# Kernel optimization log

Hardware: AMD Instinct MI355X
Metric: run time of the kernel (lower is better)

The kernel has to match this reference:

```python
import math
import jax
import jax.numpy as jnp
from jax import lax
import numpy as np

D_MODEL = 1024
BATCH = 32
SEQ = 256
DEPTH = 2
DEC_BATCH = 4
DEC_SEQ = 1024

F32 = jnp.float32
GRID_W = 64
EPS = 1e-6
GN_EPS = 1e-5
S5_WIDTH = D_MODEL // 2
S5_GROUP_CH = 16
S5_GROUPS = S5_WIDTH // S5_GROUP_CH
S5_STATE = 64
RET_WIDTH = D_MODEL // 2
RET_HEADS = 4
RET_DK = RET_WIDTH // RET_HEADS
RET_DV = RET_WIDTH // RET_HEADS
RET_CHUNK = 128
ROPE_BASE = 10000.0
HY_WIDTH = D_MODEL // 2
HY_ORDER = 2
HY_BANDS = 16
HY_EMB = 1 + 2 * HY_BANDS
HY_HIDDEN = 64
HY_DECAY_MIN = -math.log(1e-2) / 1.5
HY_DECAY_MAX = -math.log(1e-2) / 0.3
N_BRANCH = 3
IN_COLS = S5_WIDTH + 4 * RET_WIDTH + 3 * HY_WIDTH + N_BRANCH * D_MODEL
D_FF = 256 * (-(-8 * D_MODEL // (3 * 256)))


def _rms_norm(x, g):
    xf = x.astype(F32)
    y = xf * lax.rsqrt(jnp.mean(xf * xf, axis=-1, keepdims=True) + EPS)
    return (y * g.astype(F32)).astype(x.dtype)


def _head_norm(x):
    xc = x - jnp.mean(x, axis=-1, keepdims=True)
    return xc * lax.rsqrt(jnp.mean(xc * xc, axis=-1, keepdims=True) + GN_EPS)


def _diag_scan(lam_bar, bu, h0):
    if h0 is not None:
        bu = bu.at[:, 0].add(lam_bar * h0)
    a = jnp.broadcast_to(lam_bar, bu.shape)

    def combine(left, right):
        a_l, b_l = left
        a_r, b_r = right
        return a_l * a_r, a_r * b_l + b_r

    _, h = lax.associative_scan(combine, (a, bu), axis=1)
    return h


def _s5(u, lp, h0):
    bsz, L, _ = u.shape
    uf = u.astype(F32).reshape(bsz, L, S5_GROUPS, S5_GROUP_CH)
    lam = lax.complex(lp['s5_lam_re'].astype(F32), lp['s5_lam_im'].astype(F32))
    dt = jnp.exp(lp['s5_log_dt'].astype(F32))[..., None]
    lam_bar = jnp.exp(lam * dt)
    b = lax.complex(lp['s5_b_re'].astype(F32), lp['s5_b_im'].astype(F32))
    b_bar = ((lam_bar - 1.0) / lam)[..., None] * b
    c = lax.complex(lp['s5_c_re'].astype(F32), lp['s5_c_im'].astype(F32))
    bu = jnp.einsum('blgc,rgpc->rblgp', uf, b_bar)
    h_f = _diag_scan(lam_bar[0], bu[0], None if h0 is None else h0[:, 0])
    h_b = jnp.flip(_diag_scan(lam_bar[1], jnp.flip(bu[1], axis=1), None if h0 is None else h0[:, 1]), axis=1)
    y = jnp.real(jnp.einsum('blgp,gcp->blgc', h_f, c[0]) + jnp.einsum('blgp,gcp->blgc', h_b, c[1]))
    y = y.reshape(bsz, L, S5_WIDTH) + lp['s5_d'].astype(F32) * u.astype(F32)
    final = jnp.stack([h_f[:, -1], h_b[:, 0]], axis=1)
    return y.astype(u.dtype), final


def _rope_2d(x):
    L, dk = x.shape[1], x.shape[-1]
    n_rows = L // GRID_W
    rows = jnp.repeat(jnp.arange(n_rows, dtype=F32), GRID_W)
    cols = jnp.tile(jnp.arange(GRID_W, dtype=F32), n_rows)
    half = dk // 2
    n_freq = half // 2
    inv = ROPE_BASE ** (-jnp.arange(n_freq, dtype=F32) / n_freq)
    ang = jnp.concatenate([rows[:, None] * inv, cols[:, None] * inv], axis=-1)
    cos = jnp.cos(ang)[None, :, None, :]
    sin = jnp.sin(ang)[None, :, None, :]
    x1, x2 = x[..., :half], x[..., half:]
    return jnp.concatenate([x1 * cos - x2 * sin, x1 * sin + x2 * cos], axis=-1)


def _retention_dir(q, k, v, log_g, inclusive, s0=None, q0=None):
    bsz, L, H, dk = q.shape
    dv = v.shape[-1]
    n = L // RET_CHUNK
    qc = q.reshape(bsz, n, RET_CHUNK, H, dk)
    kc = k.reshape(bsz, n, RET_CHUNK, H, dk)
    vc = v.reshape(bsz, n, RET_CHUNK, H, dv)
    pos = jnp.arange(RET_CHUNK, dtype=F32)
    diff = pos[:, None] - pos[None, :]
    mask = (diff >= 0) if inclusive else (diff > 0)
    decay = jnp.where(mask[None], jnp.exp(log_g[:, None, None] * jnp.maximum(diff, 0.0)[None]), 0.0)
    scores = jnp.einsum('bnihd,bnjhd->bnhij', qc, kc) * decay
    intra = jnp.einsum('bnhij,bnjhe->bnihe', scores, vc)
    k_decay = jnp.exp(log_g[:, None] * (RET_CHUNK - 1.0 - pos)[None])
    kv = jnp.einsum('bnjhd,hj,bnjhe->nbhde', kc, k_decay, vc)
    chunk_decay = jnp.exp(log_g * RET_CHUNK)[:, None, None]

    def step(s, kv_n):
        return chunk_decay * s + kv_n, s

    s_final, s_prev = lax.scan(step, jnp.zeros((bsz, H, dk, dv), F32), kv)
    q_decay = jnp.exp(log_g[:, None] * (pos + 1.0)[None])
    cross = jnp.einsum('bnihd,nbhde,hi->bnihe', qc, s_prev, q_decay)
    out = (intra + cross).reshape(bsz, L, H, dv)
    if s0 is not None:
        t = jnp.arange(L, dtype=F32) + (1.0 if inclusive else 0.0)
        out = out + jnp.einsum('blhd,bhde,hl->blhe', q0, s0, jnp.exp(log_g[:, None] * t[None]))
    return out, s_final


def _flip_seq(a):
    return jnp.flip(a, axis=1)


def _retention_bidir(q, k, v, log_g, q_ctx=None, s0=None):
    fwd, s_f = _retention_dir(q, k, v, log_g[0], True,
                              None if s0 is None else s0[:, 0], q_ctx)
    bwd, s_b = _retention_dir(_flip_seq(q), _flip_seq(k), _flip_seq(v), log_g[1], False,
                              None if s0 is None else s0[:, 1],
                              None if q_ctx is None else _flip_seq(q_ctx))
    return fwd + _flip_seq(bwd), jnp.stack([s_f, s_b], axis=1)


def _short_conv(x, w, b):
    L = x.shape[1]
    xp = jnp.pad(x, ((0, 0), (1, 1), (0, 0)))
    return xp[:, :L] * w[0] + xp[:, 1:L + 1] * w[1] + xp[:, 2:] * w[2] + b


def _hyena_filter_spectra(L, lp):
    t = jnp.arange(L, dtype=F32)
    t_norm = t / L
    bands = jnp.linspace(1e-4, HY_BANDS - 1, HY_BANDS, dtype=F32)
    ang = (2.0 * math.pi / L) * t[:, None] * bands[None, :]
    z = jnp.concatenate([t_norm[:, None], jnp.cos(ang), -jnp.sin(ang)], axis=-1)
    freq = lp['hy_freq'].astype(F32)
    hid = jnp.sin(freq[0] * (z @ lp['hy_w1'].astype(F32) + lp['hy_b1'].astype(F32)))
    hid = jnp.sin(freq[1] * (hid @ lp['hy_w2'].astype(F32) + lp['hy_b2'].astype(F32)))
    filt = (hid @ lp['hy_w3'].astype(F32)).reshape(L, 2, HY_ORDER, HY_WIDTH)
    rate = jnp.linspace(HY_DECAY_MIN, HY_DECAY_MAX, HY_WIDTH, dtype=F32)
    filt = filt * jnp.exp(-t_norm[:, None, None, None] * rate)
    fwd, bwd = filt[:, 0], filt[:, 1]
    kern = jnp.concatenate([fwd, jnp.zeros((1, HY_ORDER, HY_WIDTH), F32), bwd[:0:-1]], axis=0)
    kern = kern * lax.rsqrt(jnp.sum(kern * kern, axis=0, keepdims=True) + EPS)
    return jnp.fft.rfft(kern, axis=0)


def _hyena(hy, lp):
    L = hy.shape[1]
    z = _short_conv(hy.astype(F32), lp['hy_conv_w'].astype(F32), lp['hy_conv_b'].astype(F32))
    x1, x2, v = jnp.split(z, 3, axis=-1)
    spec = _hyena_filter_spectra(L, lp)
    bias = lp['hy_bias'].astype(F32)
    out = v
    for o, gate in enumerate((x1, x2)):
        conv = jnp.fft.irfft(jnp.fft.rfft(out, n=2 * L, axis=1) * spec[None, :, o], n=2 * L, axis=1)[:, :L]
        out = gate * (conv + bias[o] * out)
    return out.astype(hy.dtype)


def _mixer(h, lp, latent, s5_h0, ret_s0):
    bsz, L, _ = h.shape
    widths = [S5_WIDTH, RET_WIDTH, RET_WIDTH, RET_WIDTH, RET_WIDTH, 3 * HY_WIDTH]
    cuts = [int(cv) for cv in np.cumsum(widths)]
    u, q, k, v, g, hy, gate_logits = jnp.split(h @ lp['w_in'], cuts, axis=-1)
    y_s5, s5_state = _s5(u, lp, s5_h0)
    a, b = jnp.split(jax.nn.gelu(y_s5) @ lp['w_s5_glu'], 2, axis=-1)
    br_s5 = a * jax.nn.sigmoid(b)
    q = q.astype(F32).reshape(bsz, L, RET_HEADS, RET_DK)
    k = k.astype(F32).reshape(bsz, L, RET_HEADS, RET_DK) * (RET_DK ** -0.5)
    v = v.astype(F32).reshape(bsz, L, RET_HEADS, RET_DV)
    log_g = jnp.log1p(-jnp.exp(lp['ret_decay'].astype(F32)))
    if latent:
        ret, ret_state = _retention_bidir(_rope_2d(q), _rope_2d(k), v, log_g, q, ret_s0)
    else:
        ret, ret_state = _retention_bidir(q, k, v, log_g)
    ret = _head_norm(ret).reshape(bsz, L, RET_WIDTH) * jax.nn.silu(g.astype(F32))
    br_ret = ret.astype(h.dtype) @ lp['w_ret_o']
    br_hy = _hyena(hy, lp) @ lp['w_hy_o']
    gates = jax.nn.sigmoid(gate_logits.astype(F32)).astype(h.dtype).reshape(bsz, L, N_BRANCH, D_MODEL)
    merged = gates[:, :, 0] * br_s5 + gates[:, :, 1] * br_ret + gates[:, :, 2] * br_hy
    return merged @ lp['w_out'], s5_state, ret_state


def _swiglu(h, w_in, w_out):
    a, b = jnp.split(h @ w_in, 2, axis=-1)
    return (jax.nn.silu(a) * b) @ w_out


def _layer(x, cond, lp, latent, s5_h0, ret_s0):
    mod = (cond @ lp['w_mod'] + lp['b_mod'])[:, None, :]
    sh1, sc1, g1, sh2, sc2, g2 = jnp.split(mod, 6, axis=-1)
    h = _rms_norm(x, lp['norm1']) * (1.0 + sc1) + sh1
    mix, s5_state, ret_state = _mixer(h, lp, latent, s5_h0, ret_s0)
    x = x + g1 * mix
    h = _rms_norm(x, lp['norm2']) * (1.0 + sc2) + sh2
    x = x + g2 * _swiglu(h, lp['w_ffn_in'], lp['w_ffn_out'])
    return x, s5_state, ret_state


def setup_inputs(seed: int = 0) -> dict:
    key = jax.random.key(seed)
    ks = jax.random.split(key, 36)

    def nrm(i, shape, scale):
        return scale * jax.random.normal(ks[i], shape, F32)

    s5_shape = (DEPTH, 2, S5_GROUPS, S5_STATE)
    lam_im = jnp.pi * jnp.arange(S5_STATE, dtype=F32) + nrm(12, s5_shape, 0.01)
    ret_decay = -(5.0 + jnp.arange(RET_HEADS, dtype=F32)) * math.log(2.0) + nrm(20, (DEPTH, 2, RET_HEADS), 0.05)
    return {
        'x_prompt': nrm(0, (BATCH, SEQ, D_MODEL), 1.0),
        'x_sample': nrm(1, (DEC_BATCH, DEC_SEQ, D_MODEL), 1.0),
        'state_s5': nrm(2, (DEC_BATCH, DEPTH, 2, S5_GROUPS, S5_STATE, 2), 0.1),
        'state_ret': nrm(3, (DEC_BATCH, DEPTH, 2, RET_HEADS, RET_DK, RET_DV), 0.5),
        'c': nrm(4, (DEC_BATCH, D_MODEL), 1.0),
# ... rest of the reference not shown
```

## Files before the change

kernel.hip:

```cpp
#include <hip/hip_runtime.h>
#include <hip/hip_cooperative_groups.h>
#include <cstdio>
namespace cg = cooperative_groups;

#ifndef MULTI
#define MULTI 0
#endif

typedef unsigned short u16;
using bf16x8 = __attribute__((ext_vector_type(8))) short;
using f32x4 = __attribute__((ext_vector_type(4))) float;
using u32x4 = __attribute__((ext_vector_type(4))) unsigned;
using u32x2 = __attribute__((ext_vector_type(2))) unsigned;
#define DEV __device__ __forceinline__

constexpr int MT = 12288;
constexpr size_t OFF_WT = 0;
constexpr int WIN_O = 0, WGLU_O = 7340032, WRETO_O = 8388608, WHYO_O = 8912896, WOUT_O = 9437184, WFIN_O = 10485760, WFOUT_O = 16252928;
constexpr size_t OFF_G = 38273024;
constexpr size_t OFF_H = 48758784;
constexpr size_t OFF_ZA = 73924608;
constexpr size_t OFF_HYZ = 124256256;
constexpr size_t OFF_VT = 162004992;
constexpr size_t OFF_KT = 174587904;
// ... 497 lines not shown
  }
}

DEV void ret_task(const Params& p, int l, int task, char* smem) {
  const int tid = TID(), lane = tid & 63, wid = tid >> 6, fr = lane & 15, fq = lane >> 4;
  int seq, h, qt; bool lat;
  if (task < 256) { lat = true; seq = task >> 6; h = (task >> 4) & 3; qt = task & 15; }
  else { int t2 = task - 256; lat = false; seq = t2 >> 4; h = (t2 >> 2) & 3; qt = t2 & 3; }
  const int L = lat ? 1024 : 256;
  const int row0 = lat ? 8192 + seq * 1024 : seq * 256;
  u16* sK = (u16*)smem; u16* sV = sK + 64 * 136; u16* sP = sV + 128 * 72 + wid * 16 * 72;
  u16* ZA = (u16*)(WS(p) + OFF_ZA);
  const u16* QR = (const u16*)(WS(p) + OFF_QR);
  const u16* VT = (const u16*)(WS(p) + OFF_VT);
  const float lgf = log1pf(-expf(INP(p, 20)[(l * 2 + 0) * 4 + h])), lgb = log1pf(-expf(INP(p, 20)[(l * 2 + 1) * 4 + h]));
  const int qrow = qt * 64 + wid * 16;
  const u16* qsrc = lat ? QR + (size_t)(row0 - 8192 + qrow + fr) * 512 + h * 128 : ZA + (size_t)(row0 + qrow + fr) * 2048 + 512 + h * 128;
  bf16x8 qa[4];
#pragma unroll
  for (int ks = 0; ks < 4; ks++) qa[ks] = *(const bf16x8*)(qsrc + ks * 32 + fq * 8);
  f32x4 o[8];
#pragma unroll
  for (int n = 0; n < 8; n++) o[n] = f32x4{0.f, 0.f, 0.f, 0.f};
  const u16* Kbase = ZA + (size_t)row0 * 2048 + 1024 + h * 128;
  const u16* Vbase = lat ? VT + (size_t)8192 * 512 + (size_t)((seq * 4 + h) * 128) * 1024 : VT + (size_t)((seq * 4 + h) * 128) * 256;
  const int nkt = L >> 6;
  for (int jt = 0; jt < nkt; jt++) {
    __syncthreads();
#pragma unroll
    for (int i = 0; i < 4; i++) {
      int id = tid + i * 256; int r = id >> 4, ch = id & 15;
      *(u32x4*)(sK + r * 136 + ch * 8) = *(const u32x4*)(Kbase + (size_t)(jt * 64 + r) * 2048 + ch * 8);
    }
#pragma unroll
    for (int i = 0; i < 4; i++) {
      int id = tid + i * 256; int e = id >> 3, ch = id & 7;
      *(u32x4*)(sV + e * 72 + ch * 8) = *(const u32x4*)(Vbase + (size_t)e * L + jt * 64 + ch * 8);
    }
    __syncthreads();
    f32x4 s[4];
#pragma unroll
    for (int nt = 0; nt < 4; nt++) s[nt] = f32x4{0.f, 0.f, 0.f, 0.f};
    {
      const u16* kp = sK + fr * 136 + fq * 8;
      bf16x8 b_cur = *(const bf16x8*)(kp);
      bf16x8 b_nxt = *(const bf16x8*)(kp + 32);
#pragma unroll
      for (int i = 0; i < 16; i++) {
        bf16x8 b_n2 = b_nxt;
        if (i + 2 < 16) b_n2 = *(const bf16x8*)(kp + ((i + 2) >> 2) * 16 * 136 + ((i + 2) & 3) * 32);
        __builtin_amdgcn_sched_barrier(0);
        s[i >> 2] = __builtin_amdgcn_mfma_f32_16x16x32_bf16(qa[i & 3], b_cur, s[i >> 2], 0, 0, 0);
        __builtin_amdgcn_sched_barrier(0);
        b_cur = b_nxt; b_nxt = b_n2;
      }
    }
#pragma unroll
    for (int nt = 0; nt < 4; nt++)
#pragma unroll
      for (int j = 0; j < 4; j++) {
        int d = (qrow + fq * 4 + j) - (jt * 64 + nt * 16 + fr);
        float w = d >= 0 ? __expf(lgf * (float)d) : __expf(lgb * (float)(-d));
        sP[(fq * 4 + j) * 72 + nt * 16 + fr] = f2bf(s[nt][j] * w);
      }
    asm volatile("s_waitcnt lgkmcnt(0)" ::: "memory");
    {
      bf16x8 pa[2];
      pa[0] = *(const bf16x8*)(sP + fr * 72 + fq * 8);
      pa[1] = *(const bf16x8*)(sP + fr * 72 + 32 + fq * 8);
      const u16* vp = sV + fr * 72 + fq * 8;
      bf16x8 b_cur = *(const bf16x8*)(vp);
      bf16x8 b_nxt = *(const bf16x8*)(vp + 16 * 72);
#pragma unroll
      for (int i = 0; i < 16; i++) {
        bf16x8 b_n2 = b_nxt;
        if (i + 2 < 16) b_n2 = *(const bf16x8*)(vp + ((i + 2) & 7) * 16 * 72 + ((i + 2) >> 3) * 32);
        __builtin_amdgcn_sched_barrier(0);
        o[i & 7] = __builtin_amdgcn_mfma_f32_16x16x32_bf16(pa[i >> 3], b_cur, o[i & 7], 0, 0, 0);
        __builtin_amdgcn_sched_barrier(0);
        b_cur = b_nxt; b_nxt = b_n2;
      }
    }
    asm volatile("s_waitcnt lgkmcnt(0)" ::: "memory");
  }
  if (lat) {
    const u16* q0src = ZA + (size_t)(row0 + qrow + fr) * 2048 + 512 + h * 128;
    bf16x8 q0[4];
#pragma unroll
    for (int ks = 0; ks < 4; ks++) q0[ks] = *(const bf16x8*)(q0src + ks * 32 + fq * 8);
#pragma unroll 1
    for (int dir = 0; dir < 2; dir++) {
      const u16* S0 = (const u16*)(WS(p) + OFF_S0T) + (size_t)((((seq * 2 + l) * 2 + dir) * 4 + h)) * 16384;
      float wj[4];
#pragma unroll
      for (int j = 0; j < 4; j++) { int gi = qrow + fq * 4 + j; wj[j] = dir == 0 ? __expf(lgf * (float)(gi + 1)) : __expf(lgb * (float)(L - 1 - gi)); }
#pragma unroll
      for (int n2 = 0; n2 < 8; n2++) {
        f32x4 tmp = {0.f, 0.f, 0.f, 0.f};
#pragma unroll
        for (int ks = 0; ks < 4; ks++) {
          bf16x8 b = *(const bf16x8*)(S0 + (size_t)(n2 * 16 + fr) * 128 + ks * 32 + fq * 8);
          tmp = __builtin_amdgcn_mfma_f32_16x16x32_bf16(q0[ks], b, tmp, 0, 0, 0);
        }
#pragma unroll
        for (int j = 0; j < 4; j++) o[n2][j] += wj[j] * tmp[j];
        asm volatile("" ::: "memory");
      }
    }
  }
#pragma unroll
  for (int j = 0; j < 4; j++) {
    float s = 0.f;
#pragma unroll
    for (int n2 = 0; n2 < 8; n2++) s += o[n2][j];
    s += __shfl_xor(s, 1, 64); s += __shfl_xor(s, 2, 64); s += __shfl_xor(s, 4, 64); s += __shfl_xor(s, 8, 64);
    float mean = s * (1.f / 128.f);
    float v = 0.f;
#pragma unroll
    for (int n2 = 0; n2 < 8; n2++) { float dd = o[n2][j] - mean; v += dd * dd; }
    v += __shfl_xor(v, 1, 64); v += __shfl_xor(v, 2, 64); v += __shfl_xor(v, 4, 64); v += __shfl_xor(v, 8, 64);
    float rstd = rsqrtf(v * (1.f / 128.f) + 1e-5f);
    size_t rbase = (size_t)(row0 + qrow + fq * 4 + j) * 2048;
#pragma unroll
    for (int n2 = 0; n2 < 8; n2++) {
      int e = n2 * 16 + fr;
      float gv = bf2f(ZA[rbase + 1536 + h * 128 + e]);
      ZA[rbase + 512 + h * 128 + e] = f2bf((o[n2][j] - mean) * rstd * gv);
    }
  }
}

DEV bf16x8 scale8(u32x4 raw, const float (&w)[8]) {
  union { u32x4 u; bf16x8 v; } r;
#pragma unroll
  for (int q = 0; q < 4; q++) {
    float a = __uint_as_float(raw[q] << 16) * w[q * 2], b = __uint_as_float(raw[q] & 0xffff0000u) * w[q * 2 + 1];
    r.u[q] = pack2(a, b);
  }
  return r.v;
}

DEV void retstate_task(const Params& p, int l, int task) {
  const int tid = TID(), lane = tid & 63, wid = tid >> 6, fr = lane & 15, fq = lane >> 4;
  int seq = task >> 3, h = (task >> 1) & 3, dir = task & 1;
  const u16* KT = (const u16*)(WS(p) + OFF_KT) + (size_t)((seq * 4 + h) * 128) * 256;
  const u16* VT = (const u16*)(WS(p) + OFF_VT) + (size_t)((seq * 4 + h) * 128) * 256;
  const float lg = log1pf(-expf(INP(p, 20)[(l * 2 + dir) * 4 + h]));
  f32x4 acc[2][8];
#pragma unroll
  for (int m = 0; m < 2; m++)
#pragma unroll
    for (int n = 0; n < 8; n++) acc[m][n] = f32x4{0.f, 0.f, 0.f, 0.f};
#pragma unroll 1
  for (int ks = 0; ks < 8; ks++) {
    float w[8];
#pragma unroll
    for (int jj = 0; jj < 8; jj++) { int j = ks * 32 + fq * 8 + jj; w[jj] = __expf(lg * (float)(dir == 0 ? 255 - j : j)); }
    bf16x8 a[2];
#pragma unroll
    for (int m = 0; m < 2; m++) a[m] = scale8(*(const u32x4*)(KT + (size_t)(wid * 32 + m * 16 + fr) * 256 + ks * 32 + fq * 8), w);
#pragma unroll
    for (int n = 0; n < 8; n++) {
      bf16x8 b = *(const bf16x8*)(VT + (size_t)(n * 16 + fr) * 256 + ks * 32 + fq * 8);
#pragma unroll
      for (int m = 0; m < 2; m++) acc[m][n] = __builtin_amdgcn_mfma_f32_16x16x32_bf16(a[m], b, acc[m][n], 0, 0, 0);
    }
  }
  float* o = OUTP(p) + 13107200 + ((((size_t)seq * 2 + l) * 2 + dir) * 4 + h) * 16384;
#pragma unroll
  for (int m = 0; m < 2; m++)
#pragma unroll
    for (int n = 0; n < 8; n++)
#pragma unroll
      for (int j = 0; j < 4; j++) o[(size_t)(wid * 32 + m * 16 + fq * 4 + j) * 128 + n * 16 + fr] = acc[m][n][j];
}

template <bool LAT>
DEV void hyena_mfma(const Params& p, int l, int task, char* smem) {
  constexpr int L = LAT ? 1024 : 256;
  constexpr int NV = LAT ? 4 : 16;
  constexpr int RS = L + 8, CS = 2 * L + 16;
  constexpr int MPW = L / 64, NKS = L / 32, NCH = L / 8, Lsel = LAT ? 1 : 0;
  const int tid = TID(), lane = tid & 63, wid = tid >> 6, fr = lane & 15, fq = lane >> 4;
  const int c = LAT ? task : (task >> 1);
  const int sg = LAT ? 0 : (task & 1);
  u16* CP = (u16*)smem; u16* XV = CP + 8 * CS; u16* GS = XV + NV * RS; u16* O1 = GS + NV * RS;
  const u16* HYT = (const u16*)(WS(p) + OFF_HYZ);
  u16* HYOT = (u16*)(WS(p) + OFF_OUT1) + (size_t)MT * 512;
  const float* cw = INP(p, 22) + (size_t)l * 3 * 1536; const float* cb = INP(p, 23) + l * 1536;
  auto sconv = [&](int arr, u16* dstA) {
    const int ch = arr * 512 + c;
    const float w0 = cw[ch], w1 = cw[1536 + ch], w2 = cw[3072 + ch], bb = cb[ch];
#pragma unroll
    for (int i = 0; i < (NV * NCH) / 256; i++) {
      int id = tid + i * 256; int n = id / NCH, t8 = (id % NCH) * 8;
      const u16* src = LAT ? HYT + (size_t)8192 * 1536 + ((size_t)n * 1536 + ch) * 1024 + t8 : HYT + ((size_t)(sg * 16 + n) * 1536 + ch) * 256 + t8;
      u32x4 raw = *(const u32x4*)src;
      float h[10];
      h[0] = t8 > 0 ? bf2f(src[-1]) : 0.f;
      h[9] = t8 + 8 < L ? bf2f(src[8]) : 0.f;
#pragma unroll
      for (int q = 0; q < 4; q++) { h[1 + 2 * q] = __uint_as_float(raw[q] << 16); h[2 + 2 * q] = __uint_as_float(raw[q] & 0xffff0000u); }
      u32x4 o;
#pragma unroll
      for (int q = 0; q < 4; q++) o[q] = pack2(w0 * h[2 * q] + w1 * h[2 * q + 1] + w2 * h[2 * q + 2] + bb, w0 * h[2 * q + 1] + w1 * h[2 * q + 2] + w2 * h[2 * q + 3] + bb);
      *(u32x4*)(dstA + n * RS + t8) = o;
    }
  };
  __syncthreads();
  sconv(0, GS);
  sconv(2, XV);
  const int rr = (-fr) & 7;
  const u16* cpl = CP + rr * CS + (L + 8 * fq - fr - rr);
#pragma unroll 1
  for (int o = 0; o < 2; o++) {
    if (o == 1) sconv(1, GS);
    u16* FL = o == 0 ? O1 : XV;
    const float* Gp = (const float*)(WS(p) + OFF_G) + (Lsel ? 524288 : 0) + (size_t)o * (2 * L) * 512 + c;
    if (tid < 2 * L / 8) {
      float f[8];
#pragma unroll
      for (int j = 0; j < 8; j++) { int u = tid * 8 + j; f[j] = u > 0 ? Gp[(size_t)(2 * L - u) * 512] : 0.f; }
      u32x4 v; v[0] = pack2(f[0], f[1]); v[1] = pack2(f[2], f[3]); v[2] = pack2(f[4], f[5]); v[3] = pack2(f[6], f[7]);
      *(u32x4*)(FL + tid * 8) = v;
    }
    if (tid < 2) *(u32x4*)(FL + 2 * L + tid * 8) = u32x4{0u, 0u, 0u, 0u};
    __syncthreads();
    if (tid < 2 * L / 8) {
      u32x4 a = *(const u32x4*)(FL + tid * 8), b = *(const u32x4*)(FL + tid * 8 + 8);
      unsigned d[8] = {a[0], a[1], a[2], a[3], b[0], b[1], b[2], b[3]};
#pragma unroll
      for (int r = 0; r < 8; r++) {
        u32x4 ov;
#pragma unroll
        for (int q = 0; q < 4; q++) ov[q] = (r & 1) ? ((d[q + (r >> 1)] >> 16) | (d[q + (r >> 1) + 1] << 16)) : d[q + (r >> 1)];
        *(u32x4*)(CP + r * CS + tid * 8) = ov;
      }
    }
    __syncthreads();
    float rn;
    {
      constexpr int NTB = LAT ? 128 : 32;
      const float* SP = (const float*)(WS(p) + WS_END) + ((size_t)l * 160 + (LAT ? 32 : 0)) * 2048 + o * 512 + c;
      float ssum = 0.f;
      for (int tb = lane; tb < NTB; tb += 64) ssum += SP[(size_t)tb * 2048] + SP[(size_t)tb * 2048 + 1024];
#pragma unroll
      for (int off = 32; off > 0; off >>= 1) ssum += __shfl_xor(ssum, off, 64);
      rn = rsqrtf(ssum + 1e-6f);
    }
    const float bias = INP(p, 30)[(l * 2 + o) * 512 + c];
    const u16* Xs = o == 0 ? XV : O1;
    f32x4 acc[MPW];
#pragma unroll
    for (int mi = 0; mi < MPW; mi++) acc[mi] = f32x4{0.f, 0.f, 0.f, 0.f};
    const bf16x8 zero8 = {0, 0, 0, 0, 0, 0, 0, 0};
    {
      bf16x8 b_next = (fr < NV) ? *(const bf16x8*)(Xs + fr * RS + fq * 8) : zero8;
#pragma unroll 1
      for (int ks = 0; ks < NKS; ks++) {
        const bf16x8 b = b_next;
        const u16* ap = cpl - 16 * (wid * MPW) + 32 * ks;
        bf16x8 a_cur = *(const bf16x8*)(ap);
        bf16x8 a_nxt = *(const bf16x8*)(ap - 16);
        if (ks + 1 < NKS) b_next = (fr < NV) ? *(const bf16x8*)(Xs + fr * RS + (ks + 1) * 32 + fq * 8) : zero8;
#pragma unroll
        for (int mi = 0; mi < MPW; mi++) {
          bf16x8 a_n2 = a_nxt;
          if (mi + 2 < MPW) a_n2 = *(const bf16x8*)(ap - 16 * (mi + 2));
          __builtin_amdgcn_sched_barrier(0);
          acc[mi] = __builtin_amdgcn_mfma_f32_16x16x32_bf16(a_cur, b, acc[mi], 0, 0, 0);
          __builtin_amdgcn_sched_barrier(0);
          a_cur = a_nxt; a_nxt = a_n2;
        }
      }
    }
    if (fr < NV) {
      const u16* gate = GS;
      const u16* vin = o == 0 ? XV : O1;
#pragma unroll
      for (int mi = 0; mi < MPW; mi++) {
        const int t0 = (wid * MPW + mi) * 16 + fq * 4;
        u32x2 gq = *(const u32x2*)(gate + fr * RS + t0), vq = *(const u32x2*)(vin + fr * RS + t0);
        float g4[4] = {__uint_as_float(gq[0] << 16), __uint_as_float(gq[0] & 0xffff0000u), __uint_as_float(gq[1] << 16), __uint_as_float(gq[1] & 0xffff0000u)};
        float v4[4] = {__uint_as_float(vq[0] << 16), __uint_as_float(vq[0] & 0xffff0000u), __uint_as_float(vq[1] << 16), __uint_as_float(vq[1] & 0xffff0000u)};
        float r4[4];
#pragma unroll
        for (int j = 0; j < 4; j++) r4[j] = g4[j] * (acc[mi][j] * rn + bias * v4[j]);
        if (o == 0) {
          u32x2 ov; ov[0] = pack2(r4[0], r4[1]); ov[1] = pack2(r4[2], r4[3]);
          *(u32x2*)(O1 + fr * RS + t0) = ov;
        } else {
          u16* dst = LAT ? HYOT + (size_t)8192 * 512 + ((size_t)fr * 512 + c) * 1024 + t0 : HYOT + ((size_t)(sg * 16 + fr) * 512 + c) * 256 + t0;
          u32x2 ov; ov[0] = pack2(r4[0], r4[1]); ov[1] = pack2(r4[2], r4[3]);
          *(u32x2*)dst = ov;
        }
      }
    }
    __syncthreads();
  }
}

DEV void phaseD(const Params& p, int l, char* smem) {
  const int nbt = gridDim.x, bt = BID();
  const bool ded = nbt >= 128;
  const bool s5only = ded && bt < 64;
  const int nb = ded ? nbt - 64 : nbt, b = ded ? bt - 64 : bt;
  const int BIG = 1 << 28;
#pragma unroll 1
  for (int t = s5only ? BIG : b; t < 512; t += nb) hyena_mfma<true>(p, l, t, smem);
#pragma unroll 1
  for (int t = s5only ? BIG : (b + nb - (512 % nb)) % nb; t < 768; t += nb) ret_task(p, l, t, smem);
  {
    int st, step, lo;
    if (s5only) { st = bt; step = BIG; }
    else { lo = ded ? 64 : 0; st = lo + (b + 2 * nb - ((512 + 768) % nb)) % nb; step = nb; }
#pragma unroll 1
    for (int t = st; t < 576; t += step) s5_task(p, l, t, smem);
  }
#pragma unroll 1
  for (int t = s5only ? BIG : (b + 3 * nb - ((512 + 768 + 576) % nb)) % nb; t < 1024; t += nb) hyena_mfma<false>(p, l, t, smem);
#pragma unroll 1
  for (int t = s5only ? BIG : (b + 4 * nb - ((512 + 768 + 576 + 1024) % nb)) % nb; t < 256; t += nb) retstate_task(p, l, t);
}

DEV void phaseE(const Params& p, char* smem) {
  const u16* HYOT = (const u16*)(WS(p) + OFF_OUT1) + (size_t)MT * 512;
  u16* HYO = (u16*)(WS(p) + OFF_OUT1);
  u16* sm = (u16*)smem;
  const int tx = TID() & 63, ty = TID() >> 6;
  for (int tile = BID(); tile < 192 * 8; tile += gridDim.x) {
    int rt = tile >> 3, c0 = (tile & 7) * 64; int row0 = rt * 64;
    const u16* src = row0 < 8192 ? HYOT + ((size_t)(row0 >> 8) * 512 + c0) * 256 + (row0 & 255)
                                 : HYOT + (size_t)8192 * 512 + ((size_t)((row0 - 8192) >> 10) * 512 + c0) * 1024 + ((row0 - 8192) & 1023);
    const int L = row0 < 8192 ? 256 : 1024;
    __syncthreads();
#pragma unroll
    for (int i = 0; i < 16; i++) { int cc = ty + i * 4; sm[cc * 66 + tx] = src[(size_t)cc * L + tx]; }
    __syncthreads();
#pragma unroll
    for (int i = 0; i < 16; i++) { int tt = ty + i * 4; HYO[(size_t)(row0 + tt) * 512 + c0 + tx] = sm[tx * 66 + tt]; }
  }
}

DEV void phaseF(const Params& p, int l, char* smem) {
  u16* sA = (u16*)smem; u16* T = (u16*)smem;
  const u16* H = (const u16*)(WS(p) + OFF_H);
  const u16* WT = (const u16*)(WS(p) + OFF_WT);
  const u16* ZA = (const u16*)(WS(p) + OFF_ZA); const u16* HYO = (const u16*)(WS(p) + OFF_OUT1);
  u16* MG = (u16*)(WS(p) + OFF_YP);
  for (int tile = BID(); tile < 96 * 16; tile += gridDim.x) {
    int tm = tile >> 4, tn = tile & 15; int row0 = tm * 128, n0 = tn * 64;
    f32x4 a1[4][2], a2[4][2], tt[4][2];
    const u16* Hrow = H + (size_t)row0 * 1024;
    zero_acc<4, 2>(a1); zero_acc<4, 2>(tt);
#pragma unroll 1
    for (int ps = 0; ps < 7; ps++) {
      const u16* Ap; const u16* Bp; int lda, K;
      switch (ps) {
        case 0: Ap = ZA + (size_t)row0 * 2048; lda = 2048; Bp = WT + WGLU_O + (size_t)n0 * 512; K = 512; break;
        case 1: Ap = ZA + (size_t)row0 * 2048; lda = 2048; Bp = WT + WGLU_O + (size_t)(1024 + n0) * 512; K = 512; break;
        case 3: Ap = ZA + (size_t)row0 * 2048 + 512; lda = 2048; Bp = WT + WRETO_O + (size_t)n0 * 512; K = 512; break;
        case 5: Ap = HYO + (size_t)row0 * 512; lda = 512; Bp = WT + WHYO_O + (size_t)n0 * 512; K = 512; break;
        default: Ap = Hrow; lda = 1024; Bp = WT + WIN_O + (size_t)(4096 + ((ps - 2) >> 1) * 1024 + n0) * 1024; K = 1024; break;
      }
      zero_acc<4, 2>(a2);
      gemm_loop<4, 2>(Ap, lda, Bp, K, K, a2, sA);
      if (ps == 0 || ps == 3 || ps == 5) {
#pragma unroll
        for (int m = 0; m < 4; m++)
#pragma unroll
          for (int n = 0; n < 2; n++) a1[m][n] = a2[m][n];
      } else if (ps == 1) {
#pragma unroll
        for (int m = 0; m < 4; m++)
#pragma unroll
          for (int n = 0; n < 2; n++)
#pragma unroll
            for (int j = 0; j < 4; j++) a1[m][n][j] *= sigm(a2[m][n][j]);
      } else {
#pragma unroll
        for (int m = 0; m < 4; m++)
#pragma unroll
          for (int n = 0; n < 2; n++)
#pragma unroll
            for (int j = 0; j < 4; j++) tt[m][n][j] += a1[m][n][j] * sigm(a2[m][n][j]);
      }
    }
    __syncthreads();
    acc_to_lds<4, 2, 72>(tt, T, 0);
    __syncthreads();
    copy_tile<64, 72>(T, MG + (size_t)row0 * 1024 + n0, 1024);
  }
}

template <int MF, int NF>
DEV void resid_store(const Params& p, const f32x4 (&acc)[MF][NF], int l, int chunk, int row0, int col0, bool from_input) {
  const int tid = TID(), lane = tid & 63, wid = tid >> 6, wr = wid >> 1, wc = wid & 1, fr = lane & 15, fq = lane >> 4;
  float* out = OUTP(p);
#pragma unroll
  for (int m = 0; m < MF; m++) {
    const int rb = row0 + m * 32 + wr * 16 + fq * 4;
    const int j = modidx(rb);
    const float* MOD = (const float*)(WS(p) + OFF_MOD) + (l * 5 + j) * 6144 + chunk * 1024;
    const float* BM = INP(p, 7) + l * 6144 + chunk * 1024;
#pragma unroll
    for (int n = 0; n < NF; n++) {
      int col = col0 + wc * (NF * 16) + n * 16 + fr;
      float g = MOD[col] + BM[col];
#pragma unroll
      for (int jj = 0; jj < 4; jj++) {
        int row = rb + jj;
        float xo = from_input ? xin_row(p, row)[col] : out[(size_t)row * 1024 + col];
        out[(size_t)row * 1024 + col] = xo + g * acc[m][n][jj];
      }
    }
  }
}

DEV void phaseG(const Params& p, int l, char* smem) {
  u16* sA = (u16*)smem;
  const u16* MG = (const u16*)(WS(p) + OFF_YP);
  const u16* W = (const u16*)(WS(p) + OFF_WT) + WOUT_O;
  for (int tile = BID(); tile < 64 * 8; tile += gridDim.x) {
    int tm = tile >> 3, tn = tile & 7;
    f32x4 acc[6][4]; zero_acc<6, 4>(acc);
    gemm_loop<6, 4>(MG + (size_t)tm * 192 * 1024, 1024, W + (size_t)tn * 128 * 1024, 1024, 1024, acc, sA);
    resid_store<6, 4>(p, acc, l, 2, tm * 192, tn * 128, l == 0);
  }
}

DEV void phaseI(const Params& p, int l, char* smem) {
  u16* sA = (u16*)smem; u16* T = (u16*)smem;
  const u16* H = (const u16*)(WS(p) + OFF_H);
  const u16* W = (const u16*)(WS(p) + OFF_WT) + WFIN_O;
  u16* ACT = (u16*)(WS(p) + OFF_ZA);
  for (int tile = BID(); tile < 48 * 44; tile += gridDim.x) {
    int tm = tile / 44, tn = tile % 44;
    f32x4 acc[8][4]; zero_acc<8, 4>(acc);
    gemm_loop<8, 4>(H + (size_t)tm * 256 * 1024, 1024, W + (size_t)tn * 128 * 1024, 1024, 1024, acc, sA);
    const int tid = TID(), lane = tid & 63, wid = tid >> 6, wr = wid >> 1, wc = wid & 1, fr = lane & 15, fq = lane >> 4;
#pragma unroll
    for (int hh = 0; hh < 2; hh++) {
      __syncthreads();
#pragma unroll
      for (int m = 0; m < 4; m++)
#pragma unroll
        for (int n = 0; n < 2; n++)
#pragma unroll
          for (int j = 0; j < 4; j++)
            T[(m * 32 + wr * 16 + fq * 4 + j) * 72 + wc * 32 + n * 16 + fr] = f2bf(silu_(acc[hh * 4 + m][2 * n][j]) * acc[hh * 4 + m][2 * n + 1][j]);
      __syncthreads();
      copy_tile<64, 72>(T, ACT + (size_t)(tm * 256 + hh * 128) * 2816 + tn * 64, 2816);
    }
  }
}

DEV void phaseJ(const Params& p, int l, char* smem) {
  u16* sA = (u16*)smem;
  const u16* ACT = (const u16*)(WS(p) + OFF_ZA);
  const u16* W = (const u16*)(WS(p) + OFF_WT) + WFOUT_O;
  for (int tile = BID(); tile < 64 * 8; tile += gridDim.x) {
    int tm = tile >> 3, tn = tile & 7;
    f32x4 acc[6][4]; zero_acc<6, 4>(acc);
    gemm_loop<6, 4>(ACT + (size_t)tm * 192 * 2816, 2816, W + (size_t)tn * 128 * 2816, 2816, 2816, acc, sA);
    resid_store<6, 4>(p, acc, l, 5, tm * 192, tn * 128, false);
  }
}


#define XB_TMO      128
#define XB_XCNT(j)  (256  + 64 * (j))
#define XB_XSUB(j)  (1280 + 64 * (j))
#define XB_XGEN(j)  (2304 + 64 * (j))
#define XB_TOP      3328
#define XB_TOPGEN   3392
#define XB_SPIN_CAP (1u << 22)
#define LAS __attribute__((address_space(3)))
DEV unsigned xb_ld(unsigned* p) { return __hip_atomic_load(p, __ATOMIC_RELAXED, __HIP_MEMORY_SCOPE_AGENT); }
DEV unsigned xb_add(unsigned* p, unsigned v) { return __hip_atomic_fetch_add(p, v, __ATOMIC_RELAXED, __HIP_MEMORY_SCOPE_AGENT); }
DEV unsigned xb_xcc_id() { return (unsigned)__builtin_amdgcn_s_getreg((3 << 11) | 20) & 0xFu; }
#define XB_SPIN(cond, bar) do { unsigned _sp = 0; while (cond) { __builtin_amdgcn_s_sleep(1); \
    if ((++_sp & 255u) == 0u) { if (xb_ld(&(bar)[XB_TMO])) break; if (_sp > XB_SPIN_CAP) { atomicAdd(&(bar)[XB_TMO], 1u); break; } } } } while (0)
struct XcdBarrier { unsigned* bar; unsigned x; volatile LAS unsigned* st; };
DEV XcdBarrier xcd_barrier_post(unsigned* bar, volatile LAS unsigned* st) {
  XcdBarrier b; b.bar = bar; b.x = xb_xcc_id(); b.st = st;
  if (threadIdx.x == 0) (void)xb_add(&bar[XB_XCNT(b.x)], 1u);
  return b;
}
DEV void xcd_barrier_complete(unsigned* bar, unsigned x, unsigned& nloc, unsigned& nx) {
  const unsigned G = gridDim.x * gridDim.y * gridDim.z;
  unsigned sum, cnt, mine, sp = 0u;
  for (;;) {
    sum = 0u; cnt = 0u; mine = 0u;
#pragma unroll
    for (unsigned j = 0; j < 16; ++j) { const unsigned c = xb_ld(&bar[XB_XCNT(j)]); sum += c; cnt += (c > 0u) ? 1u : 0u; mine = (j == x) ? c : mine; }
    if (sum == G) break;
    __builtin_amdgcn_s_sleep(1);
    if ((++sp & 255u) == 0u) { if (xb_ld(&bar[XB_TMO])) break; if (sp > XB_SPIN_CAP) { atomicAdd(&bar[XB_TMO], 1u); break; } }
  }
  nloc = mine > 0u ? mine : 1u; nx = cnt > 0u ? cnt : 1u;
}
DEV void xcd_barrier(const XcdBarrier& b) {
  asm volatile("s_waitcnt vmcnt(0)" ::: "memory");
  __syncthreads();
  if (threadIdx.x == 0) {
    unsigned* bar = b.bar;
    __builtin_amdgcn_s_waitcnt(0);
    unsigned nloc = b.st[0], nx = b.st[1];
    if (nloc == 0u) { xcd_barrier_complete(bar, b.x, nloc, nx); b.st[0] = nloc; b.st[1] = nx; }
    const unsigned old = xb_add(&bar[XB_XSUB(b.x)], 1u);
    const unsigned gen = old / nloc;
    if (old + 1u == (gen + 1u) * nloc) {
      __builtin_amdgcn_fence(__ATOMIC_RELEASE, "agent");
      asm volatile("s_waitcnt vmcnt(0)" ::: "memory");
      const unsigned og = xb_add(&bar[XB_TOP], 1u);
      const unsigned tg = og / nx;
      if (og + 1u == (tg + 1u) * nx) xb_add(&bar[XB_TOPGEN], 1u);
      else XB_SPIN(xb_ld(&bar[XB_TOPGEN]) == tg, bar);
      __builtin_amdgcn_fence(__ATOMIC_ACQUIRE, "agent");
      xb_add(&bar[XB_XGEN(b.x)], 1u);
      asm volatile("s_waitcnt vmcnt(0)" ::: "memory");
    } else {
      XB_SPIN(xb_ld(&bar[XB_XGEN(b.x)]) == gen, bar);
      __builtin_amdgcn_fence(__ATOMIC_ACQUIRE, "agent");
      asm volatile("s_waitcnt vmcnt(0)" ::: "memory");
    }
  }
  __syncthreads();
}

constexpr int SMEM_BYTES = 57792;

DEV void run_phase(const Params& p, int ph, int l, char* smem) {
  switch (ph) {
    case 0: phaseA(p, smem); break;
    case 1: norm_phase(p, l, 0); if (l == 1) layer_prep(p, 1, smem); break;
    case 2: phaseC(p, l, smem); break;
    case 3: phaseD(p, l, smem); break;
    case 4: phaseE(p, smem); break;
    case 5: phaseF(p, l, smem); break;
    case 6: phaseG(p, l, smem); break;
    case 7: norm_phase(p, l, 1); break;
    case 8: phaseI(p, l, smem); break;
    case 9: phaseJ(p, l, smem); break;
    case 10: norm_phase(p, 0, 2); break;
  }
}

#if MULTI
__global__ void __launch_bounds__(256, 2) kphase(Params p, int ph, int l) {
  __shared__ __attribute__((aligned(16))) char smem[SMEM_BYTES];
  run_phase(p, ph, l, smem);
}
#else
__global__ void __launch_bounds__(256, 2) mega(Params p) {
  __shared__ __attribute__((aligned(16))) char smem[SMEM_BYTES];
  __shared__ uint4 xb_words;
  cg::grid_group grid = cg::this_grid();
  if (threadIdx.x == 0) xb_words = make_uint4(0u, 0u, 0u, 0u);
  __syncthreads();
  XcdBarrier xb = xcd_barrier_post((unsigned*)(p.ws + OFF_BAR), (volatile LAS unsigned*)&xb_words);
  run_phase(p, 0, 0, smem);
  grid.sync();
  for (int l = 0; l < 2; l++) {
    for (int ph = 1; ph <= 9; ph++) {
      run_phase(p, ph, l, smem);
      xcd_barrier(xb);
    }
  }
  run_phase(p, 10, 0, smem);
}
#endif

extern "C" void kernel_launch(void* const* d_in, const int* in_sizes, int n_in, void* d_out, int out_size, void* d_ws, size_t ws_size, hipStream_t stream) {
  Params p{};
  for (int i = 0; i < 36; i++) p.in[i] = (const float*)d_in[i];
  p.out = (float*)d_out;
  p.ws = (char*)d_ws;
  hipMemsetAsync((char*)d_ws + OFF_MOD, 0, ZERO_BYTES, stream);
  static int grid_blocks = 0;
#if MULTI
  if (!grid_blocks) {
    int dev = 0, cus = 0, per_cu = 0;
    hipGetDevice(&dev);
    hipDeviceGetAttribute(&cus, hipDeviceAttributeMultiprocessorCount, dev);
    hipOccupancyMaxActiveBlocksPerMultiprocessor(&per_cu, kphase, 256, 0);
    if (per_cu > 2) per_cu = 2;
    if (per_cu < 1) per_cu = 1;
    grid_blocks = cus * per_cu;
  }
  kphase<<<grid_blocks, 256, 0, stream>>>(p, 0, 0);
  for (int l = 0; l < 2; l++)
    for (int ph = 1; ph <= 9; ph++) kphase<<<grid_blocks, 256, 0, stream>>>(p, ph, l);
  kphase<<<grid_blocks, 256, 0, stream>>>(p, 10, 0);
#else
  if (!grid_blocks) {
    int dev = 0, cus = 0, per_cu = 0;
    hipGetDevice(&dev);
    hipDeviceGetAttribute(&cus, hipDeviceAttributeMultiprocessorCount, dev);
    hipOccupancyMaxActiveBlocksPerMultiprocessor(&per_cu, mega, 256, 0);
    if (per_cu > 2) per_cu = 2;
    if (per_cu < 1) per_cu = 1;
    grid_blocks = cus * per_cu;
  }
  void* args[] = {&p};
  hipError_t e = hipLaunchCooperativeKernel((void*)mega, dim3(grid_blocks), dim3(256), args, 0, stream);
  if (e != hipSuccess) fprintf(stderr, "cooperative launch failed: %s (grid %d)\n", hipGetErrorString(e), grid_blocks);
#endif
}
```

Baseline: 3.155 ms.

## Replace static round-robin task assignment in phase D with atomic work-stealing queues

Phase D previously split the retention, Hyena, S5 and state tasks across blocks with a fixed strided schedule. It now has each block pull task indices from per-pool global atomic counters, running the retention tasks first, so uneven task costs balance dynamically. The first 64 blocks still each handle one dedicated S5 task when the grid is large enough. The change adds two barriers and one atomic per task, and depends on the counters at OFF_BAR+3600 being zeroed before each launch; no reset appears here.

```diff
diff --git a/kernel.hip b/kernel.hip
--- a/kernel.hip
+++ b/kernel.hip
@@ -823,25 +823,21 @@
 
 DEV void phaseD(const Params& p, int l, char* smem) {
   const int nbt = gridDim.x, bt = BID();
-  const bool ded = nbt >= 128;
-  const bool s5only = ded && bt < 64;
-  const int nb = ded ? nbt - 64 : nbt, b = ded ? bt - 64 : bt;
-  const int BIG = 1 << 28;
-#pragma unroll 1
-  for (int t = s5only ? BIG : b; t < 512; t += nb) hyena_mfma<true>(p, l, t, smem);
-#pragma unroll 1
-  for (int t = s5only ? BIG : (b + nb - (512 % nb)) % nb; t < 768; t += nb) ret_task(p, l, t, smem);
-  {
-    int st, step, lo;
-    if (s5only) { st = bt; step = BIG; }
-    else { lo = ded ? 64 : 0; st = lo + (b + 2 * nb - ((512 + 768) % nb)) % nb; step = nb; }
-#pragma unroll 1
-    for (int t = st; t < 576; t += step) s5_task(p, l, t, smem);
-  }
-#pragma unroll 1
-  for (int t = s5only ? BIG : (b + 3 * nb - ((512 + 768 + 576) % nb)) % nb; t < 1024; t += nb) hyena_mfma<false>(p, l, t, smem);
-#pragma unroll 1
-  for (int t = s5only ? BIG : (b + 4 * nb - ((512 + 768 + 576 + 1024) % nb)) % nb; t < 256; t += nb) retstate_task(p, l, t);
+  __shared__ int s_task;
+  unsigned* ctr = (unsigned*)(WS(p) + OFF_BAR) + 3600 + l * 8;
+  if (nbt >= 128 && bt < 64) {
+    s5_task(p, l, bt, smem);
+    return;
+  }
+  const int s5lo = nbt >= 128 ? 64 : 0;
+#define PULL(pool, limit, body) for (;;) { __syncthreads(); if (threadIdx.x == 0) s_task = (int)atomicAdd(&ctr[pool], 1u); __syncthreads(); \
+                                           const int t = s_task; if (t >= (limit)) break; body; }
+  PULL(0, 768, ret_task(p, l, t, smem))
+  PULL(1, 512, hyena_mfma<true>(p, l, t, smem))
+  PULL(2, 576 - s5lo, s5_task(p, l, s5lo + t, smem))
+  PULL(3, 1024, hyena_mfma<false>(p, l, t, smem))
+  PULL(4, 256, retstate_task(p, l, t))
+#undef PULL
 }
 
 DEV void phaseE(const Params& p, char* smem) {
```

After: 3.109 ms. No clear change (-1.5%).
